# Optimization experiments

Measured on AMD Instinct MI355X. Metric: run time of the kernel, lower is better.

The kernel has to match this reference:

```python
"""Hybrid autoregressive decoder trunk with four interleaved token mixers.

Layer i uses token mixer (i mod 4) alone and is followed by a dense squared-ReLU MLP:
  0: chunked spatial-gating MLP (gMLP style, causal 128x128 position mixing per channel group)
  1: short gated convolution (LFM2 style, B * conv3(C * h))
  2: multi-scale causal pooling (PoolFormer style, windows 2/4/8/16 per channel group)
  3: DSA sparse attention (lightning indexer -> top-k -> gathered MLA-style latent MQA attention)
Pre-RMSNorm before every sub-layer, plain residual adds, final RMSNorm. NoPE.

Inputs: x (BATCH, SEQ, D_MODEL) float32 plus per-layer weights (leading dim = number of
layers of that mixer type). Output: (BATCH, SEQ, D_MODEL).
"""
import jax, jax.numpy as jnp
from jax import lax

D_MODEL = 1024
BATCH = 16
SEQ = 4096
DEPTH = 4

N_MIXERS = 4
EPS = 1e-6
D_FF = 4 * D_MODEL

A_CHUNK = 128
A_GROUPS = 8
A_WIDTH = D_MODEL
A_GDIM = A_WIDTH // A_GROUPS

B_WIDTH = D_MODEL
B_KSIZE = 3

C_WINDOWS = (2, 4, 8, 16)
C_GROUPS = len(C_WINDOWS)
C_GDIM = D_MODEL // C_GROUPS

D_HEADS = 16
D_LAT = 128
D_VDIM = D_MODEL // D_HEADS
D_IDX_HEADS = 8
D_IDX_DIM = 64
D_TOPK_MAX = 256
D_QBLOCK = 128
D_SPLITS = (D_HEADS * D_LAT,
            D_HEADS * D_LAT + D_LAT,
            D_HEADS * D_LAT + D_LAT + D_IDX_HEADS * D_IDX_DIM,
            D_HEADS * D_LAT + D_LAT + D_IDX_HEADS * D_IDX_DIM + D_IDX_DIM)
D_IN_COLS = D_SPLITS[-1] + D_IDX_HEADS


def _type_counts():
    return [sum(1 for i in range(DEPTH) if i % N_MIXERS == m) for m in range(N_MIXERS)]


def rmsnorm(x, g):
    xf = x.astype(jnp.float32)
    y = xf * lax.rsqrt(jnp.mean(xf * xf, axis=-1, keepdims=True) + EPS)
    return (y * g.astype(jnp.float32)).astype(x.dtype)


def mixer_chunked_sgu(h, w_in, v_g, w_s, b_s, w_out):
    bsz, L, _ = h.shape
    z = jax.nn.gelu(h @ w_in)
    u, v = jnp.split(z, 2, axis=-1)
    v = rmsnorm(v, v_g)
    n = L // A_CHUNK
    v = v.reshape(bsz, n, A_CHUNK, A_GROUPS, A_GDIM)
    causal = jnp.tril(jnp.ones((A_CHUNK, A_CHUNK), dtype=bool))
    ws = jnp.where(causal[None], w_s, jnp.zeros_like(w_s)).astype(v.dtype)
    s = jnp.einsum('gts,bnsgc->bntgc', ws, v) + b_s.T.astype(v.dtype)[None, None, :, :, None]
    s = s.reshape(bsz, L, A_WIDTH)
    return (u * s) @ w_out


def mixer_short_conv(h, w_in, conv_w, w_out):
    bg, cg, hv = jnp.split(h @ w_in, 3, axis=-1)
    z = cg * hv
    y = lax.conv_general_dilated(z, conv_w.astype(z.dtype), window_strides=(1,),
                                 padding=[(B_KSIZE - 1, 0)],
                                 dimension_numbers=('NWC', 'WIO', 'NWC'),
                                 feature_group_count=B_WIDTH)
    return (bg * y) @ w_out


def mixer_multiscale_pool(h, w_in, w_grp, scale):
    bsz, L, _ = h.shape
    z = h @ w_in
    zf = z.astype(jnp.float32).reshape(bsz, L, C_GROUPS, C_GDIM)
    cs = jnp.cumsum(zf, axis=1)
    cs = jnp.concatenate([jnp.zeros_like(cs[:, :1]), cs], axis=1)
    t = jnp.arange(L)
    pooled = []
    for g, w in enumerate(C_WINDOWS):
        lo = jnp.maximum(t + 1 - w, 0)
        seg = cs[:, 1:, g] - cs[:, lo, g]
        cnt = (t + 1 - lo).astype(jnp.float32)
        pooled.append(seg / cnt[None, :, None])
    pooled = jnp.stack(pooled, axis=2) - zf
    y = jnp.einsum('blgc,gcd->blgd', pooled.astype(z.dtype), w_grp)
    return y.reshape(bsz, L, D_MODEL) * scale


def mixer_dsa(h, w_in, kv_g, w_uv, w_out):
    bsz, L, _ = h.shape
    topk = min(D_TOPK_MAX, L // 4)
    q, c, qi, ki, wi = jnp.split(h @ w_in, list(D_SPLITS), axis=-1)
    q = q.reshape(bsz, L, D_HEADS, D_LAT)
    c = rmsnorm(c, kv_g)
    qi = qi.reshape(bsz, L, D_IDX_HEADS, D_IDX_DIM)
    wi = wi * (D_IDX_HEADS ** -0.5 * D_IDX_DIM ** -0.5)
    n_blk = L // D_QBLOCK
    key_pos = jnp.arange(L)

    def to_blocks(a):
        return a.reshape(bsz, n_blk, D_QBLOCK, *a.shape[2:]).swapaxes(0, 1)

    def block(args):
        qb, qib, wib, blk = args
        qpos = blk * D_QBLOCK + jnp.arange(D_QBLOCK)
        logits = jnp.einsum('bthd,bsd->bths', qib, ki)
        score = jnp.einsum('bths,bth->bts', jax.nn.relu(logits).astype(jnp.float32),
                           wib.astype(jnp.float32))
        causal = key_pos[None, :] <= qpos[:, None]
        score = jnp.where(causal[None], score, -jnp.inf)
        _, idx = lax.top_k(score, topk)
        kv_sel = jax.vmap(lambda cb, ib: cb[ib])(c, idx)
        valid = idx <= qpos[None, :, None]
        att = jnp.einsum('bthd,btkd->bthk', qb, kv_sel).astype(jnp.float32) * (D_LAT ** -0.5)
        att = jnp.where(valid[:, :, None, :], att, -jnp.inf)
        p = jax.nn.softmax(att, axis=-1).astype(c.dtype)
        return jnp.einsum('bthk,btkd->bthd', p, kv_sel)

    o = lax.map(block, (to_blocks(q), to_blocks(qi), to_blocks(wi), jnp.arange(n_blk)))
    o = o.swapaxes(0, 1).reshape(bsz, L, D_HEADS, D_LAT)
    o = jnp.einsum('blhc,hcv->blhv', o, w_uv).reshape(bsz, L, D_HEADS * D_VDIM)
    return o @ w_out


def channel_mlp(h, w1, w2):
    a = jax.nn.relu(h @ w1)
    return (a * a) @ w2


def setup_inputs(seed: int = 0) -> dict:
    key = jax.random.key(seed)
    ks = iter(jax.random.split(key, 32))
    nA, nB, nC, nD = _type_counts()
    f32 = jnp.float32

    def nrm(shape, scale):
        return jax.random.normal(next(ks), shape, f32) * scale

    def gain(shape):
        return 1.0 + 0.02 * jax.random.normal(next(ks), shape, f32)

    return {
        "x": jax.random.normal(next(ks), (BATCH, SEQ, D_MODEL), f32),
        "norm_mix_g": gain((DEPTH, D_MODEL)),
        "norm_mlp_g": gain((DEPTH, D_MODEL)),
        "final_g": gain((D_MODEL,)),
        "a_w_in": nrm((nA, D_MODEL, 2 * A_WIDTH), D_MODEL ** -0.5),
        "a_v_g": gain((nA, A_WIDTH)),
        "a_w_s": nrm((nA, A_GROUPS, A_CHUNK, A_CHUNK), A_CHUNK ** -0.5),
        "a_b_s": gain((nA, A_GROUPS, A_CHUNK)),
        "a_w_out": nrm((nA, A_WIDTH, D_MODEL), A_WIDTH ** -0.5),
        "b_w_in": nrm((nB, D_MODEL, 3 * B_WIDTH), D_MODEL ** -0.5),
        "b_conv_w": nrm((nB, B_KSIZE, 1, B_WIDTH), B_KSIZE ** -0.5),
        "b_w_out": nrm((nB, B_WIDTH, D_MODEL), B_WIDTH ** -0.5),
        "c_w_in": nrm((nC, D_MODEL, D_MODEL), D_MODEL ** -0.5),
        "c_w_grp": nrm((nC, C_GROUPS, C_GDIM, C_GDIM), C_GDIM ** -0.5),
        "c_scale": gain((nC, D_MODEL)),
        "d_w_in": nrm((nD, D_MODEL, D_IN_COLS), D_MODEL ** -0.5),
        "d_kv_g": gain((nD, D_LAT)),
        "d_w_uv": nrm((nD, D_HEADS, D_LAT, D_VDIM), D_LAT ** -0.5),
        "d_w_out": nrm((nD, D_HEADS * D_VDIM, D_MODEL), (D_HEADS * D_VDIM) ** -0.5),
        "mlp_w1": nrm((DEPTH, D_MODEL, D_FF), D_MODEL ** -0.5),
        "mlp_w2": nrm((DEPTH, D_FF, D_MODEL), D_FF ** -0.5),
    }


def reference(x, norm_mix_g, norm_mlp_g, final_g, a_w_in, a_v_g, a_w_s, a_b_s, a_w_out,
              b_w_in, b_conv_w, b_w_out, c_w_in, c_w_grp, c_scale,
              d_w_in, d_kv_g, d_w_uv, d_w_out, mlp_w1, mlp_w2):
    for i in range(DEPTH):
        m, j = i % N_MIXERS, i // N_MIXERS
        h = rmsnorm(x, norm_mix_g[i])
        if m == 0:
            y = mixer_chunked_sgu(h, a_w_in[j], a_v_g[j], a_w_s[j], a_b_s[j], a_w_out[j])
        elif m == 1:
            y = mixer_short_conv(h, b_w_in[j], b_conv_w[j], b_w_out[j])
        elif m == 2:
            y = mixer_multiscale_pool(h, c_w_in[j], c_w_grp[j], c_scale[j])
        else:
            y = mixer_dsa(h, d_w_in[j], d_kv_g[j], d_w_uv[j], d_w_out[j])
        x = x + y
        x = x + channel_mlp(rmsnorm(x, norm_mlp_g[i]), mlp_w1[i], mlp_w2[i])
    return rmsnorm(x, final_g)
```

## Files before the change

### kernel.hip

```cpp
#include <hip/hip_runtime.h>
#include <hip/hip_cooperative_groups.h>
#include <cstdio>
namespace cg = cooperative_groups;

#ifndef PROBE_DUP
#define PROBE_DUP 0
#endif
#ifndef PROBE_TOPK
#define PROBE_TOPK 0
#endif
#define LAS __attribute__((address_space(3)))
typedef unsigned short bf16_t;
typedef short bf16x8 __attribute__((ext_vector_type(8)));
typedef float f32x4 __attribute__((ext_vector_type(4)));
typedef float f32x2 __attribute__((ext_vector_type(2)));
typedef unsigned u32x4 __attribute__((ext_vector_type(4)));
typedef unsigned u32x2 __attribute__((ext_vector_type(2)));
typedef unsigned short u16x4 __attribute__((ext_vector_type(4)));

constexpr int MTOK = 65536, DM = 1024, SEQ = 4096;
constexpr size_t MiB = 1ull << 20;
constexpr size_t WS_XB = 0;
constexpr size_t WS_BIG = 128 * MiB;
constexpr size_t WS_CN = 640 * MiB;
constexpr size_t WS_IDX = 656 * MiB;
constexpr size_t WS_SS = 800 * MiB;
constexpr size_t WS_BAR = 688 * MiB;
constexpr size_t WS_W = 692 * MiB;
constexpr size_t W_A_IN = WS_W + 0 * MiB, W_A_OUT = WS_W + 4 * MiB, W_A_S = WS_W + 6 * MiB, W_B_IN = WS_W + 7 * MiB, W_B_OUT = WS_W + 13 * MiB,
                 W_C_IN = WS_W + 15 * MiB, W_C_GRP = WS_W + 17 * MiB, W_D_IN = WS_W + 18 * MiB, W_D_COMB = WS_W + 24 * MiB, W_1 = WS_W + 28 * MiB, W_2 = WS_W + 60 * MiB;
constexpr int DSA_LD = 2816;
constexpr int LDS_BYTES = 131072 + 1024;
constexpr int NPHASE = 47;

struct Params {
    const float *x, *norm_mix_g, *norm_mlp_g, *final_g, *a_w_in, *a_v_g, *a_w_s, *a_b_s, *a_w_out, *b_w_in, *b_conv_w, *b_w_out, *c_w_in, *c_w_grp, *c_scale,
        *d_w_in, *d_kv_g, *d_w_uv, *d_w_out, *mlp_w1, *mlp_w2;
    float* out; unsigned char* ws; int ph_lo, ph_hi;
};

__device__ __forceinline__ unsigned cvt_pk_bf16(float lo, float hi) { unsigned r; asm volatile("v_cvt_pk_bf16_f32 %0, %1, %2" : "=v"(r) : "v"(lo), "v"(hi)); return r; }
__device__ __forceinline__ int opaque_tid(int wv) { int l; asm volatile("v_mbcnt_lo_u32_b32 %0, -1, 0\n\tv_mbcnt_hi_u32_b32 %0, -1, %0" : "=v"(l)); return wv * 64 + l; }
__device__ __forceinline__ float bflo(unsigned w) { return __uint_as_float(w << 16); }
__device__ __forceinline__ float bfhi(unsigned w) { return __uint_as_float(w & 0xffff0000u); }
__device__ __forceinline__ float wave_sum(float v) {
#pragma unroll
    for (int o = 32; o; o >>= 1) v += __shfl_xor(v, o);
    return v;
}
__device__ __forceinline__ float sum16(const float* p) { const f32x4 a = *(const f32x4*)p, b = *(const f32x4*)(p + 4), c = *(const f32x4*)(p + 8), d = *(const f32x4*)(p + 12);
    return (((a[0] + a[1]) + (a[2] + a[3])) + ((b[0] + b[1]) + (b[2] + b[3]))) + (((c[0] + c[1]) + (c[2] + c[3])) + ((d[0] + d[1]) + (d[2] + d[3]))); }
__device__ __forceinline__ float xrow16_max(float x) {
    auto s = __builtin_amdgcn_permlane16_swap(__float_as_uint(x), __float_as_uint(x), false, false);
    x = fmaxf(__uint_as_float(s[0]), __uint_as_float(s[1]));
    auto t = __builtin_amdgcn_permlane32_swap(__float_as_uint(x), __float_as_uint(x), false, false);
    return fmaxf(__uint_as_float(t[0]), __uint_as_float(t[1]));
}
__device__ __forceinline__ float xrow16_sum(float x) {
    auto s = __builtin_amdgcn_permlane16_swap(__float_as_uint(x), __float_as_uint(x), false, false);
    x = __uint_as_float(s[0]) + __uint_as_float(s[1]);
    auto t = __builtin_amdgcn_permlane32_swap(__float_as_uint(x), __float_as_uint(x), false, false);
    return __uint_as_float(t[0]) + __uint_as_float(t[1]);
}
__device__ __forceinline__ unsigned off_b(unsigned row, unsigned ch) { return 256u * row + 16u * (ch ^ (((row & 3) << 2) | ((row >> 2) & 3))); }
__device__ __forceinline__ bf16x8 tr_read2(unsigned a0, unsigned a1) {
    u16x4 lo, hi;
    asm volatile("ds_read_b64_tr_b16 %0, %2\n\tds_read_b64_tr_b16 %1, %3\n\ts_waitcnt lgkmcnt(0)" : "=&v"(lo), "=&v"(hi) : "v"(a0), "v"(a1) : "memory");
    bf16x8 r; r[0] = (short)lo[0]; r[1] = (short)lo[1]; r[2] = (short)lo[2]; r[3] = (short)lo[3]; r[4] = (short)hi[0]; r[5] = (short)hi[1]; r[6] = (short)hi[2]; r[7] = (short)hi[3];
    return r;
}
__device__ __forceinline__ void tr_read8(const unsigned (&a)[8], bf16x8 (&r)[4]) {
    u16x4 v0, v1, v2, v3, v4, v5, v6, v7;
    asm volatile("ds_read_b64_tr_b16 %0, %8\n\tds_read_b64_tr_b16 %1, %9\n\tds_read_b64_tr_b16 %2, %10\n\tds_read_b64_tr_b16 %3, %11\n\t"
                 "ds_read_b64_tr_b16 %4, %12\n\tds_read_b64_tr_b16 %5, %13\n\tds_read_b64_tr_b16 %6, %14\n\tds_read_b64_tr_b16 %7, %15\n\ts_waitcnt lgkmcnt(0)"
                 : "=&v"(v0), "=&v"(v1), "=&v"(v2), "=&v"(v3), "=&v"(v4), "=&v"(v5), "=&v"(v6), "=&v"(v7)
                 : "v"(a[0]), "v"(a[1]), "v"(a[2]), "v"(a[3]), "v"(a[4]), "v"(a[5]), "v"(a[6]), "v"(a[7]) : "memory");
    const u16x4 lo[4] = {v0, v2, v4, v6}, hi[4] = {v1, v3, v5, v7};
#pragma unroll
    for (int i = 0; i < 4; ++i) { r[i][0] = (short)lo[i][0]; r[i][1] = (short)lo[i][1]; r[i][2] = (short)lo[i][2]; r[i][3] = (short)lo[i][3]; r[i][4] = (short)hi[i][0]; r[i][5] = (short)hi[i][1]; r[i][6] = (short)hi[i][2]; r[i][7] = (short)hi[i][3]; }
}

namespace pg8 {
constexpr int BM = 256, BK = 64, HALF = 128, HTB = HALF * BK * 2, STAGE_BYTES = 8 * HTB, NXCD = 8, WGM = 8;
__device__ __forceinline__ int lds_byte(int r, int c) { const int st = (r >> 4) * 2 + (c >> 5), rr = r & 15, cc = c & 31, ob = rr * 64 + cc * 2; return st * 1024 + (ob ^ (((ob >> 9) & 1) << 5)); }
__device__ __forceinline__ void stage_rc(int b, int& R, int& C) { const int st = b / 1024, sb = b % 1024, swz = sb ^ (((sb >> 9) & 1) << 5); R = (st >> 1) * 16 + swz / 64; C = (st & 1) * 32 + (swz % 64) / 2; }
__device__ __forceinline__ int perm32(int rho) { const int n = rho >> 4, i = rho & 15; return 8 * (i >> 2) + 4 * n + (i & 3); }
struct Unit { int pm, pn; };
struct Gemm { const bf16_t* A; const bf16_t* Bt; int M, N, K, lda, apn; };
struct StaticOrder {
    int nM, nN, nwg, G, c;
    __device__ void init(int M, int N, int G_, int c_) { nM = M / BM; nN = N / BM; nwg = nM * nN; G = G_; c = c_; }
    __device__ bool next(int i, Unit& u) const {
        const long L = (long)i * G + c; if (L >= nwg) return false;
        int wgid = (int)L; { const int q = nwg / NXCD, r = nwg % NXCD, xcd = wgid % NXCD, off = wgid / NXCD; wgid = (xcd < r ? xcd * (q + 1) : r * (q + 1) + (xcd - r) * q) + off; }
        const int nig = WGM * nN, gid = wgid / nig, fm = gid * WGM, gsz = (nM - fm) < WGM ? (nM - fm) : WGM;
        u.pm = fm + ((wgid % nig) % gsz); u.pn = (wgid % nig) / gsz; return true;
    }
};

__device__ __forceinline__ float gelu_tanh(float x) {
    const float y = 0.7978845608f * (x + 0.044715f * x * x * x);
    const float e = __builtin_amdgcn_exp2f(-2.885390082f * y);
    return x * __builtin_amdgcn_rcpf(1.0f + e);
}
struct EpiAct {
    static constexpr bool PERM = true;
    bf16_t* O; int ldc; const float* ss_in; float* ssv; int ACT;
    __device__ __forceinline__ void operator()(const f32x4 (&acc)[2][2][4][2], const Unit& u, int wr, int wc, int fr, int fq) const {
        const int row0 = u.pm * BM + wr * 64 + fr, col0 = u.pn * BM + wc * 32 + 8 * fq;
        float rsv[2][4];
#pragma unroll
        for (int ai = 0; ai < 2; ++ai)
#pragma unroll
            for (int m = 0; m < 4; ++m) {
                const f32x4 pz = *(const f32x4*)(ss_in + (size_t)(row0 + ai * HALF + m * 16) * 16 + 4 * fq);
// ... 295 lines not shown
    for (size_t it = gtid; it < (size_t)4096 * 128; it += gsz) {
        const int ch = (int)(it & 127) * 8, rb = (int)(it >> 7); const int r0 = rb * 16;
        float w0[8], w1[8], w2[8], zm2[8], zm1[8];
#pragma unroll
        for (int j = 0; j < 8; ++j) { w0[j] = p.b_conv_w[ch + j]; w1[j] = p.b_conv_w[1024 + ch + j]; w2[j] = p.b_conv_w[2048 + ch + j]; zm2[j] = 0.f; zm1[j] = 0.f; }
        const int tpos0 = r0 & (SEQ - 1);
        for (int d = 2; d >= 1; --d) {
            if (tpos0 - d >= 0) {
                const bf16_t* rp = bch + (size_t)(r0 - d) * 3072; const u32x4 c = *(const u32x4*)(rp + 1024 + ch), h = *(const u32x4*)(rp + 2048 + ch);
                float zz[8] = {bflo(c.x) * bflo(h.x), bfhi(c.x) * bfhi(h.x), bflo(c.y) * bflo(h.y), bfhi(c.y) * bfhi(h.y), bflo(c.z) * bflo(h.z), bfhi(c.z) * bfhi(h.z), bflo(c.w) * bflo(h.w), bfhi(c.w) * bfhi(h.w)};
#pragma unroll
                for (int j = 0; j < 8; ++j) { if (d == 2) zm2[j] = zz[j]; else zm1[j] = zz[j]; }
            }
        }
        for (int r4 = r0; r4 < r0 + 16; r4 += 4) {
            u32x4 bq[4], cq[4], hq[4];
#pragma unroll
            for (int k = 0; k < 4; ++k) { const bf16_t* rp = bch + (size_t)(r4 + k) * 3072; bq[k] = *(const u32x4*)(rp + ch); cq[k] = *(const u32x4*)(rp + 1024 + ch); hq[k] = *(const u32x4*)(rp + 2048 + ch); }
#pragma unroll
            for (int k = 0; k < 4; ++k) {
                const u32x4 b = bq[k], c = cq[k], h = hq[k];
                float zz[8] = {bflo(c.x) * bflo(h.x), bfhi(c.x) * bfhi(h.x), bflo(c.y) * bflo(h.y), bfhi(c.y) * bfhi(h.y), bflo(c.z) * bflo(h.z), bfhi(c.z) * bfhi(h.z), bflo(c.w) * bflo(h.w), bfhi(c.w) * bfhi(h.w)};
                float bb[8] = {bflo(b.x), bfhi(b.x), bflo(b.y), bfhi(b.y), bflo(b.z), bfhi(b.z), bflo(b.w), bfhi(b.w)};
                float o[8];
#pragma unroll
                for (int j = 0; j < 8; ++j) { o[j] = bb[j] * (w0[j] * zm2[j] + w1[j] * zm1[j] + w2[j] * zz[j]); zm2[j] = zm1[j]; zm1[j] = zz[j]; }
                u32x4 w; w.x = cvt_pk_bf16(o[0], o[1]); w.y = cvt_pk_bf16(o[2], o[3]); w.z = cvt_pk_bf16(o[4], o[5]); w.w = cvt_pk_bf16(o[6], o[7]);
                *(u32x4*)(gated + (size_t)(r4 + k) * 1024 + ch) = w;
            }
        }
    }
}

__device__ __forceinline__ void ld8(const bf16_t* ptr, float (&f)[8]) {
    const u32x4 v = *(const u32x4*)ptr; f[0] = bflo(v.x); f[1] = bfhi(v.x); f[2] = bflo(v.y); f[3] = bfhi(v.y); f[4] = bflo(v.z); f[5] = bfhi(v.z); f[6] = bflo(v.w); f[7] = bfhi(v.w);
}
__device__ void phase_pool(const Params& p, int wv) {
    unsigned char* ws = p.ws; const bf16_t* z = (const bf16_t*)(ws + WS_BIG); bf16_t* pooled = (bf16_t*)(ws + WS_BIG + 128 * MiB);
    const size_t gtid = (size_t)blockIdx.x * 512 + opaque_tid(wv), gsz = (size_t)gridDim.x * 512;
    for (size_t it = gtid; it < (size_t)2048 * 128; it += gsz) {
        const int lane = (int)(it & 63), wv = (int)(it >> 6), chunk = (wv & 3) * 32 + (lane & 31), rb = (wv >> 2) * 2 + (lane >> 5);
        const int ch = chunk * 8, w = 2 << (ch >> 8), r0 = rb * 32;
        float S[8];
#pragma unroll
        for (int j = 0; j < 8; ++j) S[j] = 0.f;
        const int tpos0 = r0 & (SEQ - 1);
        for (int d = 1; d <= w; ++d) {
            if (tpos0 - d >= 0) { float f[8]; ld8(z + (size_t)(r0 - d) * 1024 + ch, f);
#pragma unroll
                for (int j = 0; j < 8; ++j) S[j] += f[j]; }
        }
        for (int r4 = r0; r4 < r0 + 32; r4 += 4) {
            u32x4 fa[4], oa[4];
#pragma unroll
            for (int k = 0; k < 4; ++k) { const int r = r4 + k; fa[k] = *(const u32x4*)(z + (size_t)r * 1024 + ch);
                const int rr = ((r & (SEQ - 1)) - w >= 0) ? r - w : r; oa[k] = *(const u32x4*)(z + (size_t)rr * 1024 + ch); }
#pragma unroll
            for (int k = 0; k < 4; ++k) {
                const int r = r4 + k, tpos = r & (SEQ - 1);
                float f[8] = {bflo(fa[k].x), bfhi(fa[k].x), bflo(fa[k].y), bfhi(fa[k].y), bflo(fa[k].z), bfhi(fa[k].z), bflo(fa[k].w), bfhi(fa[k].w)};
#pragma unroll
                for (int j = 0; j < 8; ++j) S[j] += f[j];
                if (tpos - w >= 0) { float o[8] = {bflo(oa[k].x), bfhi(oa[k].x), bflo(oa[k].y), bfhi(oa[k].y), bflo(oa[k].z), bfhi(oa[k].z), bflo(oa[k].w), bfhi(oa[k].w)};
#pragma unroll
                    for (int j = 0; j < 8; ++j) S[j] -= o[j]; }
                const int cnt = (tpos + 1 < w) ? tpos + 1 : w; const float inv = 1.0f / (float)cnt;
                u32x4 o; o.x = cvt_pk_bf16(S[0] * inv - f[0], S[1] * inv - f[1]); o.y = cvt_pk_bf16(S[2] * inv - f[2], S[3] * inv - f[3]);
                o.z = cvt_pk_bf16(S[4] * inv - f[4], S[5] * inv - f[5]); o.w = cvt_pk_bf16(S[6] * inv - f[6], S[7] * inv - f[7]);
                *(u32x4*)(pooled + (size_t)r * 1024 + ch) = o;
            }
        }
    }
}

__device__ __forceinline__ int cnt_ge8(const unsigned* v, unsigned cand) {
    unsigned long long m0, m1, m2, m3, m4, m5, m6, m7;
    asm("v_cmp_le_u32_e64 %0, %8, %9\n\tv_cmp_le_u32_e64 %1, %8, %10\n\tv_cmp_le_u32_e64 %2, %8, %11\n\tv_cmp_le_u32_e64 %3, %8, %12\n\t"
        "v_cmp_le_u32_e64 %4, %8, %13\n\tv_cmp_le_u32_e64 %5, %8, %14\n\tv_cmp_le_u32_e64 %6, %8, %15\n\tv_cmp_le_u32_e64 %7, %8, %16"
        : "=&s"(m0), "=&s"(m1), "=&s"(m2), "=&s"(m3), "=&s"(m4), "=&s"(m5), "=&s"(m6), "=&s"(m7)
        : "s"(cand), "v"(v[0]), "v"(v[1]), "v"(v[2]), "v"(v[3]), "v"(v[4]), "v"(v[5]), "v"(v[6]), "v"(v[7]));
    return (__builtin_popcountll(m0) + __builtin_popcountll(m1)) + (__builtin_popcountll(m2) + __builtin_popcountll(m3)) +
           (__builtin_popcountll(m4) + __builtin_popcountll(m5)) + (__builtin_popcountll(m6) + __builtin_popcountll(m7));
}
__device__ void phase_topk(const Params& p, LAS unsigned char* lds, int wv) {
    unsigned char* ws = p.ws;
    const int tid = opaque_tid(wv), lane = tid & 63, wave = __builtin_amdgcn_readfirstlane(tid >> 6), g4 = lane >> 4, l15 = lane & 15;
    const bf16_t* din = (const bf16_t*)(ws + WS_BIG); bf16_t* cn = (bf16_t*)(ws + WS_CN); unsigned short* idx = (unsigned short*)(ws + WS_IDX);
    LAS unsigned short* S16 = (LAS unsigned short*)lds;
    constexpr int SROW = 4112;
    { const float kg0 = p.d_kv_g[2 * lane], kg1 = p.d_kv_g[2 * lane + 1];
      for (int row4 = (blockIdx.x * 8 + wave) * 4; row4 < MTOK; row4 += gridDim.x * 32) {
        unsigned raw[4];
#pragma unroll
        for (int j = 0; j < 4; ++j) raw[j] = *(const unsigned*)(din + (size_t)(row4 + j) * DSA_LD + 2048 + 2 * lane);
#pragma unroll
        for (int j = 0; j < 4; ++j) { const float a = bflo(raw[j]), b = bfhi(raw[j]);
            const float sq = wave_sum(a * a + b * b); const float rs = rsqrtf(sq * (1.0f / 128.0f) + 1e-6f);
            *(unsigned*)(cn + (size_t)(row4 + j) * 128 + 2 * lane) = cvt_pk_bf16(a * rs * kg0, b * rs * kg1); }
      } }
    for (int unit = blockIdx.x; unit < 4096; unit += gridDim.x) {
        const int pi = (unit / (2 * (int)gridDim.x)) * (int)gridDim.x + (unit % (int)gridDim.x), hi = (unit / (int)gridDim.x) & 1;
        const int b = pi >> 7, cc = pi & 127, qt = hi ? 255 - cc : cc, qpos0 = qt * 16; const size_t rowq0 = (size_t)b * SEQ + qpos0;
        bf16x8 Aq[8][2]; float wv[8][4];
#pragma unroll
        for (int pr = 0; pr < 8; ++pr) {
            const int qg = pr >> 1, hh = pr & 1;
            const bf16_t* base = din + (rowq0 + 4 * qg + (l15 >> 2)) * DSA_LD + 2176 + (4 * hh + (l15 & 3)) * 64;
            Aq[pr][0] = *(const bf16x8*)(base + 8 * g4); Aq[pr][1] = *(const bf16x8*)(base + 32 + 8 * g4);
            const u32x2 wr = *(const u32x2*)(din + (rowq0 + 4 * qg + g4) * DSA_LD + 2752 + 4 * hh);
            wv[pr][0] = bflo(wr.x) * 0.04419417382f; wv[pr][1] = bfhi(wr.x) * 0.04419417382f; wv[pr][2] = bflo(wr.y) * 0.04419417382f; wv[pr][3] = bfhi(wr.y) * 0.04419417382f;
        }
        const int nkt = (qpos0 + 15) / 16 + 1;
        {
        bf16x8 B0[4], B1[4], N0[4], N1[4];
#pragma unroll
        for (int j = 0; j < 4; ++j) { const int kt = (wave + 8 * j < nkt) ? wave + 8 * j : 0;
            const bf16_t* kb = din + ((size_t)b * SEQ + 16 * kt + l15) * DSA_LD + 2688;
            B0[j] = *(const bf16x8*)(kb + 8 * g4); B1[j] = *(const bf16x8*)(kb + 32 + 8 * g4); }
        for (int kt0 = wave; kt0 < nkt; kt0 += 32) {
#pragma unroll
            for (int j = 0; j < 4; ++j) { const int kt = (kt0 + 32 + 8 * j < nkt) ? kt0 + 32 + 8 * j : 0;
                const bf16_t* kb = din + ((size_t)b * SEQ + 16 * kt + l15) * DSA_LD + 2688;
                N0[j] = *(const bf16x8*)(kb + 8 * g4); N1[j] = *(const bf16x8*)(kb + 32 + 8 * g4); }
#pragma unroll
            for (int j = 0; j < 4; ++j) {
                const int kt = kt0 + 8 * j;
                if (kt < nkt) {
#pragma unroll
                    for (int qg = 0; qg < 4; ++qg) {
                        float part = 0.f;
#pragma unroll
                        for (int hh = 0; hh < 2; ++hh) {
                            const int pr = 2 * qg + hh;
                            f32x4 c = (f32x4){0.f, 0.f, 0.f, 0.f};
                            c = __builtin_amdgcn_mfma_f32_16x16x32_bf16(Aq[pr][0], B0[j], c, 0, 0, 0);
                            c = __builtin_amdgcn_mfma_f32_16x16x32_bf16(Aq[pr][1], B1[j], c, 0, 0, 0);
                            part += (fmaxf(c[0], 0.f) * wv[pr][0] + fmaxf(c[1], 0.f) * wv[pr][1]) + (fmaxf(c[2], 0.f) * wv[pr][2] + fmaxf(c[3], 0.f) * wv[pr][3]);
                        }
                        const _Float16 hsc = (_Float16)(part + 0.0f);
                        S16[(4 * qg + g4) * SROW + 16 * kt + l15] = __builtin_bit_cast(unsigned short, hsc);
                    }
                }
            }
#pragma unroll
            for (int j = 0; j < 4; ++j) { B0[j] = N0[j]; B1[j] = N1[j]; }
        }
        }
        __syncthreads();
        for (int qi2 = 0; qi2 < 2; ++qi2) {
            const int ql = wave + 8 * qi2;
            const int qpos = qpos0 + ql, n = qpos + 1; unsigned short* out = idx + (rowq0 + ql) * 256;
            if (n <= 256) {
#pragma unroll
                for (int i = 0; i < 4; ++i) { const int j = lane + 64 * i; out[j] = (unsigned short)(j < n ? j : 0xFFFF); }
            } else {
                unsigned u[64];
                const int ni = (n + 63) >> 6;
#pragma unroll
                for (int blk = 0; blk < 8; ++blk) {
                    if (blk * 8 < ni) {
#pragma unroll
                        for (int i = blk * 8; i < blk * 8 + 8; ++i) { const int key = lane + 64 * i; unsigned bits = S16[ql * SROW + key]; bits ^= (bits & 0x8000u) ? 0xFFFFu : 0x8000u; u[i] = key < n ? bits : 0u; }
                    } else {
#pragma unroll
                        for (int i = blk * 8; i < blk * 8 + 8; ++i) u[i] = 0u;
                    }
                }
                unsigned T = 0u;
                for (int bit = 15; bit >= 0; --bit) {
                    const unsigned cand = __builtin_amdgcn_readfirstlane(T | (1u << bit)); int cnt = 0;
#pragma unroll
                    for (int blk = 0; blk < 8; ++blk) {
                        if (blk * 8 < ni) cnt += cnt_ge8(&u[blk * 8], cand);
                    }
                    if (cnt >= 256) T = cand;
                }
                int G = 0;
#pragma unroll
                for (int i = 0; i < 64; ++i) G += __popcll(__ballot(u[i] > T));
                const int need = 256 - G; int base = 0, tie_seen = 0;
                const unsigned long long ltmask = (1ull << lane) - 1ull;
#pragma unroll
                for (int blk = 0; blk < 8; ++blk) {
                    if (blk * 8 < ni) {
#pragma unroll
                        for (int i = blk * 8; i < blk * 8 + 8; ++i) {
                            const bool gt = u[i] > T, eq = u[i] == T;
                            const unsigned long long meq = __ballot(eq);
                            const bool sel = gt || (eq && (tie_seen + __popcll(meq & ltmask)) < need);
                            const unsigned long long msel = __ballot(sel);
                            if (sel) out[base + __popcll(msel & ltmask)] = (unsigned short)(lane + 64 * i);
                            base += __popcll(msel); tie_seen += __popcll(meq);
                        }
                    }
                }
            }
        }
        __syncthreads();
    }
}

__device__ void phase_attn(const Params& p, LAS unsigned char* lds, bool dry, int wv) {
    unsigned char* ws = p.ws;
    const int tid = opaque_tid(wv), lane = tid & 63, wave = __builtin_amdgcn_readfirstlane(tid >> 6), g4 = lane >> 4, l15 = lane & 15, q = l15 >> 2, pp = lane & 3;
    bf16_t* din = (bf16_t*)(ws + WS_BIG); const bf16_t* cn = (const bf16_t*)(ws + WS_CN); const unsigned short* idx = (const unsigned short*)(ws + WS_IDX);
    LAS unsigned char* wl = lds + wave * 8192; const unsigned wbase = (unsigned)(size_t)(unsigned char*)lds + wave * 8192;
    const float scale = 0.08838834764f;
    for (int Q = blockIdx.x * 8 + wave; Q < MTOK; Q += gridDim.x * 8) {
        const int b = Q >> 12, qpos = Q & (SEQ - 1); const int nvalid = qpos + 1 < 256 ? qpos + 1 : 256;
        bf16_t* qrow = din + (size_t)Q * DSA_LD;
        bf16x8 Bq[4];
#pragma unroll
        for (int s = 0; s < 4; ++s) Bq[s] = *(const bf16x8*)(qrow + l15 * 128 + 32 * s + 8 * g4);
        f32x4 O[8];
#pragma unroll
        for (int mt = 0; mt < 8; ++mt) O[mt] = (f32x4){0.f, 0.f, 0.f, 0.f};
        float mrun = -1e30f, lrun = 0.f;
        unsigned kid[16];
#pragma unroll
        for (int i = 0; i < 16; ++i) { const int slot = i * 16 + l15; const unsigned v = idx[(size_t)Q * 256 + slot]; kid[i] = slot < nvalid ? v : 0u; }
        bf16x8 A[2][4], An[2][4];
#pragma unroll
        for (int tl = 0; tl < 2; ++tl) { const bf16_t* crow = cn + ((size_t)b * SEQ + kid[tl]) * 128;
#pragma unroll
            for (int s = 0; s < 4; ++s) A[tl][s] = *(const bf16x8*)(crow + 32 * s + 8 * g4); }
#pragma unroll
        for (int ck = 0; ck < 8; ++ck) {
            if (ck * 32 < nvalid) {
                if (ck < 7) {
#pragma unroll
                    for (int tl = 0; tl < 2; ++tl) { const bf16_t* crow = cn + ((size_t)b * SEQ + kid[(ck < 7 ? ck + 1 : ck) * 2 + tl]) * 128;
#pragma unroll
                        for (int s = 0; s < 4; ++s) An[tl][s] = *(const bf16x8*)(crow + 32 * s + 8 * g4); }
                }
                f32x4 S0 = (f32x4){0.f, 0.f, 0.f, 0.f}, S1 = (f32x4){0.f, 0.f, 0.f, 0.f};
#pragma unroll
                for (int s = 0; s < 4; ++s) { S0 = __builtin_amdgcn_mfma_f32_16x16x32_bf16(A[0][s], Bq[s], S0, 0, 0, 0); S1 = __builtin_amdgcn_mfma_f32_16x16x32_bf16(A[1][s], Bq[s], S1, 0, 0, 0); }
#pragma unroll
                for (int tl = 0; tl < 2; ++tl)
#pragma unroll
                    for (int s = 0; s < 4; ++s) *(LAS bf16x8*)(wl + off_b(16 * tl + l15, 4 * s + g4)) = A[tl][s];
                float sv[8];
#pragma unroll
                for (int j = 0; j < 4; ++j) { const int s0 = ck * 32 + 4 * g4 + j; sv[j] = s0 < nvalid ? S0[j] * scale : -1e30f; sv[4 + j] = (s0 + 16) < nvalid ? S1[j] * scale : -1e30f; }
                float cm = fmaxf(fmaxf(fmaxf(sv[0], sv[1]), fmaxf(sv[2], sv[3])), fmaxf(fmaxf(sv[4], sv[5]), fmaxf(sv[6], sv[7])));
                cm = xrow16_max(cm);
                const float mn = fmaxf(mrun, cm), alpha = __expf(mrun - mn);
                float pv[8], ps = 0.f;
#pragma unroll
                for (int j = 0; j < 8; ++j) { pv[j] = __expf(sv[j] - mn); ps += pv[j]; }
                lrun = lrun * alpha + ps; mrun = mn;
#pragma unroll
                for (int mt = 0; mt < 8; ++mt) O[mt] *= alpha;
                union { u32x4 u; bf16x8 h; } Pb;
                Pb.u.x = cvt_pk_bf16(pv[0], pv[1]); Pb.u.y = cvt_pk_bf16(pv[2], pv[3]); Pb.u.z = cvt_pk_bf16(pv[4], pv[5]); Pb.u.w = cvt_pk_bf16(pv[6], pv[7]);
                asm volatile("s_waitcnt lgkmcnt(0)" ::: "memory");
#pragma unroll
                for (int mb = 0; mb < 2; ++mb) {
                    unsigned ad[8]; bf16x8 Av[4];
#pragma unroll
                    for (int i = 0; i < 4; ++i) { const int mt = 4 * mb + i;
                        ad[2 * i] = wbase + off_b(4 * g4 + q, 2 * mt + (pp >> 1)) + 8 * (pp & 1); ad[2 * i + 1] = wbase + off_b(16 + 4 * g4 + q, 2 * mt + (pp >> 1)) + 8 * (pp & 1); }
                    tr_read8(ad, Av);
#pragma unroll
                    for (int i = 0; i < 4; ++i) O[4 * mb + i] = __builtin_amdgcn_mfma_f32_16x16x32_bf16(Av[i], Pb.h, O[4 * mb + i], 0, 0, 0);
                }
                if (ck < 7) {
#pragma unroll
                    for (int tl = 0; tl < 2; ++tl)
#pragma unroll
                        for (int s = 0; s < 4; ++s) A[tl][s] = An[tl][s];
                }
            }
        }
// ... 61 lines not shown
        if (nloc == 0u) { xcd_barrier_complete(bar, b.x, nloc, nx); b.st[0] = nloc; b.st[1] = nx; }
        const unsigned old = xb_add(&bar[XB_XSUB(b.x)], 1u);
        const unsigned gen = old / nloc;
        if (old + 1u == (gen + 1u) * nloc) {
            __builtin_amdgcn_fence(__ATOMIC_RELEASE, "agent");
            asm volatile("s_waitcnt vmcnt(0)" ::: "memory");
            const unsigned og = xb_add(&bar[XB_TOP], 1u);
            const unsigned tg = og / nx;
            if (og + 1u == (tg + 1u) * nx) xb_add(&bar[XB_TOPGEN], 1u);
            else XB_SPIN(xb_ld(&bar[XB_TOPGEN]) == tg, bar);
            __builtin_amdgcn_fence(__ATOMIC_ACQUIRE, "agent");
            xb_add(&bar[XB_XGEN(b.x)], 1u);
            asm volatile("s_waitcnt vmcnt(0)" ::: "memory");
        } else {
            XB_SPIN(xb_ld(&bar[XB_XGEN(b.x)]) == gen, bar);
            __builtin_amdgcn_fence(__ATOMIC_ACQUIRE, "agent");
            asm volatile("s_waitcnt vmcnt(0)" ::: "memory");
        }
    }
    __syncthreads();
}

enum { K_PRO = 0, K_GACT, K_GRES, K_SGU, K_CONV, K_POOL, K_TOPK, K_ATTN, K_FINAL };
struct PhaseDesc { int kind, act, lda, apn, N, K, ldc, ss_idx, m0, M; size_t a_off, w_off; };
__device__ __forceinline__ PhaseDesc mk_act(int act, size_t w_off, int N, int ss_idx) { PhaseDesc d{}; d.kind = K_GACT; d.act = act; d.lda = 1024; d.apn = 0; d.N = N; d.K = 1024; d.ldc = N; d.ss_idx = ss_idx; d.m0 = 0; d.M = MTOK; d.a_off = WS_XB; d.w_off = w_off; return d; }
__device__ __forceinline__ PhaseDesc mk_res(size_t a_off, int lda, int apn, size_t w_off, int K, int ss_idx) { PhaseDesc d{}; d.kind = K_GRES; d.lda = lda; d.apn = apn; d.N = 1024; d.K = K; d.ss_idx = ss_idx; d.m0 = 0; d.M = MTOK; d.a_off = a_off; d.w_off = w_off; return d; }
__device__ __forceinline__ PhaseDesc mk_kind(int kind) { PhaseDesc d{}; d.kind = kind; return d; }
constexpr int MLP_Q = 4, MQ = MTOK / MLP_Q;
__device__ __forceinline__ PhaseDesc mk_mlp(int l, int j) {
    const int q = j >> 1;
    if ((j & 1) == 0) { PhaseDesc d = mk_act(2, W_1 + (size_t)l * 8 * MiB, 4096, 2 * l + 1); d.m0 = q * MQ; d.M = MQ; d.a_off = WS_XB + (size_t)q * MQ * 1024 * 2; return d; }
    PhaseDesc d = mk_res(WS_BIG, 4096, 0, W_2 + (size_t)l * 8 * MiB, 4096, 2 * l + 2); d.m0 = q * MQ; d.M = MQ; return d;
}
__device__ __forceinline__ PhaseDesc phase_desc(int ph) {
    if (ph >= 4 && ph < 12) return mk_mlp(0, ph - 4);
    if (ph >= 15 && ph < 23) return mk_mlp(1, ph - 15);
    if (ph >= 26 && ph < 34) return mk_mlp(2, ph - 26);
    if (ph >= 38 && ph < 46) return mk_mlp(3, ph - 38);
    switch (ph) {
    case 0: return mk_kind(K_PRO);
    case 1: return mk_act(1, W_A_IN, 2048, 0);
    case 2: return mk_kind(K_SGU);
    case 3: return mk_res(WS_BIG + 256 * MiB, 1024, 0, W_A_OUT, 1024, 1);
    case 12: return mk_act(0, W_B_IN, 3072, 2);
    case 13: return mk_kind(K_CONV);
    case 14: return mk_res(WS_BIG + 384 * MiB, 1024, 0, W_B_OUT, 1024, 3);
    case 23: return mk_act(0, W_C_IN, 1024, 4);
    case 24: return mk_kind(K_POOL);
    case 25: return mk_res(WS_BIG + 128 * MiB, 1024, 512, W_C_GRP, 256, 5);
    case 34: return mk_act(0, W_D_IN, DSA_LD, 6);
    case 35: return mk_kind(K_TOPK);
    case 36: return mk_kind(K_ATTN);
    case 37: return mk_res(WS_BIG, DSA_LD, 0, W_D_COMB, 2048, 7);
    default: return mk_kind(K_FINAL);
    }
}

__device__ __forceinline__ void run_phase(int ph, const Params& p, LAS unsigned char* lds, bool dry, int wv) {
    const PhaseDesc d = phase_desc(ph);
    unsigned char* ws = p.ws; float* ss = (float*)(ws + WS_SS);
    if (d.kind == K_GACT || d.kind == K_GRES) {
        pg8::Gemm g; g.A = (const bf16_t*)(ws + d.a_off); g.Bt = (const bf16_t*)(ws + d.w_off); g.M = d.M; g.N = d.N; g.K = d.K; g.lda = d.lda; g.apn = d.apn;
        pg8::StaticOrder S; S.init(d.M, d.N, gridDim.x, blockIdx.x);
        if (d.kind == K_GACT) { pg8::EpiAct E; E.O = (bf16_t*)(ws + WS_BIG); E.ldc = d.ldc; E.ss_in = ss + ((size_t)d.ss_idx * MTOK + d.m0) * 16; E.ssv = ss + (size_t)9 * MTOK * 16; E.ACT = d.act; pg8::gemm_phase(lds, g, S, E, wv); }
        else { pg8::EpiResid E; E.xb = (bf16_t*)(ws + WS_XB) + (size_t)d.m0 * DM; E.ss_out = ss + ((size_t)d.ss_idx * MTOK + d.m0) * 16; pg8::gemm_phase(lds, g, S, E, wv); }
    }
    else if (d.kind == K_PRO) phase_prologue(p, lds, wv);
    else if (d.kind == K_SGU) phase_sgu(p, lds, wv);
    else if (d.kind == K_CONV) phase_conv(p, wv);
    else if (d.kind == K_POOL) phase_pool(p, wv);
    else if (d.kind == K_TOPK) phase_topk(p, lds, wv);
    else if (d.kind == K_ATTN) phase_attn(p, lds, dry, wv);
    else phase_final(p, wv);
}

__global__ void __launch_bounds__(512, 2) fwd_megakernel(Params p) {
    extern __shared__ __attribute__((aligned(16))) unsigned char lds_raw[];
    LAS unsigned char* lds = (LAS unsigned char*)lds_raw;
    const int wv = __builtin_amdgcn_readfirstlane((int)threadIdx.x >> 6);
    volatile LAS unsigned* bst = (volatile LAS unsigned*)(lds + 131584);
    XcdBarrier xbar; xbar.bar = (unsigned*)(p.ws + WS_BAR); xbar.x = 0; xbar.st = bst;
    if (p.ph_hi - p.ph_lo > 1) {
        if (threadIdx.x == 0) { bst[0] = 0u; bst[1] = 0u; }
        __syncthreads();
        xbar = xcd_barrier_post((unsigned*)(p.ws + WS_BAR), bst, threadIdx.x == 0);
    }
    for (int ph = p.ph_lo; ph < p.ph_hi; ++ph) {
#if PROBE_DUP
        const int reps = ((PROBE_DUP >> ph) & 1) ? 2 : 1;
        for (int r = 0; r < reps; ++r) { run_phase(ph, p, lds, r + 1 < reps, wv); if (r + 1 < reps) cg::this_grid().sync(); }
#else
        run_phase(ph, p, lds, false, wv);
#endif
        if (ph + 1 < p.ph_hi) { if (ph == p.ph_lo) cg::this_grid().sync(); else xcd_barrier(xbar, opaque_tid(wv) == 0); }
    }
}

#ifndef MK_MULTI
#define MK_MULTI 0
#endif

extern "C" void kernel_launch(void* const* d_in, const int* in_sizes, int n_in, void* d_out, int out_size, void* d_ws, size_t ws_size, hipStream_t stream) {
    static int grid = 0;
    if (grid == 0) {
        int dev = 0, cus = 0, per_cu = 0;
        hipGetDevice(&dev);
        hipDeviceGetAttribute(&cus, hipDeviceAttributeMultiprocessorCount, dev);
        if (hipFuncSetAttribute((const void*)fwd_megakernel, hipFuncAttributeMaxDynamicSharedMemorySize, LDS_BYTES) != hipSuccess) { fprintf(stderr, "hipFuncSetAttribute failed\n"); grid = -1; return; }
        if (hipOccupancyMaxActiveBlocksPerMultiprocessor(&per_cu, (const void*)fwd_megakernel, 512, LDS_BYTES) != hipSuccess || per_cu < 1) { fprintf(stderr, "occupancy query: %d\n", per_cu); per_cu = 1; }
        (void)hipGetLastError();
        grid = cus * (per_cu > 1 ? 1 : per_cu);
        if (ws_size < 840 * MiB) { fprintf(stderr, "workspace too small\n"); grid = -1; return; }
    }
    if (grid < 0) return;
    Params p{};
    const float** pp = (const float**)&p;
    for (int i = 0; i < 21; ++i) pp[i] = (const float*)d_in[i];
    p.out = (float*)d_out; p.ws = (unsigned char*)d_ws;
#if MK_MULTI
    for (int ph = 0; ph < NPHASE; ++ph) {
        p.ph_lo = ph; p.ph_hi = ph + 1;
        hipLaunchKernelGGL(fwd_megakernel, dim3(grid), dim3(512), LDS_BYTES, stream, p);
    }
#else
    p.ph_lo = 0; p.ph_hi = NPHASE;
    if (hipMemsetAsync((unsigned char*)d_ws + WS_BAR, 0, XCD_BAR_WORDS * 4, stream) != hipSuccess) { fprintf(stderr, "barrier memset failed\n"); return; }
    void* args[] = {&p};
    hipError_t e = hipLaunchCooperativeKernel((const void*)fwd_megakernel, dim3(grid), dim3(512), args, LDS_BYTES, stream);
    if (e != hipSuccess) fprintf(stderr, "cooperative launch failed: %s (grid %d)\n", hipGetErrorString(e), grid);
#endif
}
```

Before: 8.872 ms.

## Replace bitwise radix top-k threshold search with two-pass LDS histogram select

The per-query top-256 threshold search used to run 16 rounds of bitwise binary search, each counting candidates across all 64 registers with ballots. It now builds a 256-bin LDS histogram on the high byte of each key, then a second histogram on the low byte within the selected bin, and finds both bins with a wave prefix scan. Separately, the barrier-word memset moves from a host-side hipMemsetAsync into the kernel (block 0 zeroes it before the first grid sync), and the top-k unit mapping gains a fallback for grids that do not tile evenly. This costs extra LDS per block and LDS atomic traffic, and the change in barrier initialisation ordering carries a correctness risk.

```diff
diff --git a/kernel.hip b/kernel.hip
--- a/kernel.hip
+++ b/kernel.hip
@@ -5,6 +5,9 @@
 
 #ifndef PROBE_DUP
 #define PROBE_DUP 0
+#endif
+#ifndef TOPK_HIST
+#define TOPK_HIST 1
 #endif
 #ifndef PROBE_TOPK
 #define PROBE_TOPK 0
@@ -30,7 +33,7 @@
 constexpr size_t W_A_IN = WS_W + 0 * MiB, W_A_OUT = WS_W + 4 * MiB, W_A_S = WS_W + 6 * MiB, W_B_IN = WS_W + 7 * MiB, W_B_OUT = WS_W + 13 * MiB,
                  W_C_IN = WS_W + 15 * MiB, W_C_GRP = WS_W + 17 * MiB, W_D_IN = WS_W + 18 * MiB, W_D_COMB = WS_W + 24 * MiB, W_1 = WS_W + 28 * MiB, W_2 = WS_W + 60 * MiB;
 constexpr int DSA_LD = 2816;
-constexpr int LDS_BYTES = 131072 + 1024;
+constexpr int LDS_BYTES = 131072 + 1024 + 8192;
 constexpr int NPHASE = 47;
 
 struct Params {
@@ -492,6 +495,22 @@
     return (__builtin_popcountll(m0) + __builtin_popcountll(m1)) + (__builtin_popcountll(m2) + __builtin_popcountll(m3)) +
            (__builtin_popcountll(m4) + __builtin_popcountll(m5)) + (__builtin_popcountll(m6) + __builtin_popcountll(m7));
 }
+__device__ __forceinline__ void hist_find(LAS unsigned* hist, int lane, int target, int& bin, int& above) {
+    const u32x4 h = *(LAS u32x4*)(hist + 4 * lane);
+    const int tot = (int)(h.x + h.y + h.z + h.w);
+    int suf = tot;
+#pragma unroll
+    for (int o = 1; o < 64; o <<= 1) { const int t = __shfl_down(suf, o); if (lane + o < 64) suf += t; }
+    const int excl = suf - tot;
+    const bool mine = (excl < target) && (suf >= target);
+    int b, ab, c = excl;
+    if (c + (int)h.w >= target) { b = 3; ab = c; } else { c += (int)h.w;
+        if (c + (int)h.z >= target) { b = 2; ab = c; } else { c += (int)h.z;
+            if (c + (int)h.y >= target) { b = 1; ab = c; } else { c += (int)h.y; b = 0; ab = c; } } }
+    const unsigned long long m = __ballot(mine);
+    const int src = m ? (int)__ffsll((long long)m) - 1 : 0;
+    bin = __builtin_amdgcn_readlane(4 * lane + b, src); above = __builtin_amdgcn_readlane(ab, src);
+}
 __device__ void phase_topk(const Params& p, LAS unsigned char* lds, int wv) {
     unsigned char* ws = p.ws;
     const int tid = opaque_tid(wv), lane = tid & 63, wave = __builtin_amdgcn_readfirstlane(tid >> 6), g4 = lane >> 4, l15 = lane & 15;
@@ -509,7 +528,8 @@
             *(unsigned*)(cn + (size_t)(row4 + j) * 128 + 2 * lane) = cvt_pk_bf16(a * rs * kg0, b * rs * kg1); }
       } }
     for (int unit = blockIdx.x; unit < 4096; unit += gridDim.x) {
-        const int pi = (unit / (2 * (int)gridDim.x)) * (int)gridDim.x + (unit % (int)gridDim.x), hi = (unit / (int)gridDim.x) & 1;
+        const bool tiled = (4096 % (2 * (int)gridDim.x)) == 0;
+        const int pi = tiled ? (unit / (2 * (int)gridDim.x)) * (int)gridDim.x + (unit % (int)gridDim.x) : (unit >> 1), hi = tiled ? (unit / (int)gridDim.x) & 1 : (unit & 1);
         const int b = pi >> 7, cc = pi & 127, qt = hi ? 255 - cc : cc, qpos0 = qt * 16; const size_t rowq0 = (size_t)b * SEQ + qpos0;
         bf16x8 Aq[8][2]; float wv[8][4];
 #pragma unroll
@@ -560,6 +580,7 @@
         for (int qi2 = 0; qi2 < 2; ++qi2) {
             const int ql = wave + 8 * qi2;
             const int qpos = qpos0 + ql, n = qpos + 1; unsigned short* out = idx + (rowq0 + ql) * 256;
+            int lk = lane; asm volatile("" : "+v"(lk));
             if (n <= 256) {
 #pragma unroll
                 for (int i = 0; i < 4; ++i) { const int j = lane + 64 * i; out[j] = (unsigned short)(j < n ? j : 0xFFFF); }
@@ -570,12 +591,36 @@
                 for (int blk = 0; blk < 8; ++blk) {
                     if (blk * 8 < ni) {
 #pragma unroll
-                        for (int i = blk * 8; i < blk * 8 + 8; ++i) { const int key = lane + 64 * i; unsigned bits = S16[ql * SROW + key]; bits ^= (bits & 0x8000u) ? 0xFFFFu : 0x8000u; u[i] = key < n ? bits : 0u; }
+                        for (int i = blk * 8; i < blk * 8 + 8; ++i) { const int key = lk + 64 * i; unsigned bits = S16[ql * SROW + key]; bits ^= (bits & 0x8000u) ? 0xFFFFu : 0x8000u; u[i] = key < n ? bits : 0u; }
                     } else {
 #pragma unroll
                         for (int i = blk * 8; i < blk * 8 + 8; ++i) u[i] = 0u;
                     }
                 }
+#if TOPK_HIST
+                LAS unsigned* hist = (LAS unsigned*)(lds + 131600 + wave * 1024);
+                int b1, above1, b2, above2;
+                *(LAS u32x4*)(hist + 4 * lane) = (u32x4){0u, 0u, 0u, 0u};
+#pragma unroll
+                for (int blk = 0; blk < 8; ++blk) {
+                    if (blk * 8 < ni) {
+#pragma unroll
+                        for (int i = blk * 8; i < blk * 8 + 8; ++i) (void)__hip_atomic_fetch_add(hist + (u[i] >> 8), 1u, __ATOMIC_RELAXED, __HIP_MEMORY_SCOPE_WORKGROUP);
+                    }
+                }
+                hist_find(hist, lane, 256, b1, above1);
+                *(LAS u32x4*)(hist + 4 * lane) = (u32x4){0u, 0u, 0u, 0u};
+#pragma unroll
+                for (int blk = 0; blk < 8; ++blk) {
+                    if (blk * 8 < ni) {
+#pragma unroll
+                        for (int i = blk * 8; i < blk * 8 + 8; ++i) { if ((int)(u[i] >> 8) == b1) (void)__hip_atomic_fetch_add(hist + (u[i] & 255u), 1u, __ATOMIC_RELAXED, __HIP_MEMORY_SCOPE_WORKGROUP); }
+                    }
+                }
+                hist_find(hist, lane, 256 - above1, b2, above2);
+                const unsigned T = ((unsigned)b1 << 8) | (unsigned)b2;
+                const int G = above1 + above2;
+#else
                 unsigned T = 0u;
                 for (int bit = 15; bit >= 0; --bit) {
                     const unsigned cand = __builtin_amdgcn_readfirstlane(T | (1u << bit)); int cnt = 0;
@@ -588,6 +633,7 @@
                 int G = 0;
 #pragma unroll
                 for (int i = 0; i < 64; ++i) G += __popcll(__ballot(u[i] > T));
+#endif
                 const int need = 256 - G; int base = 0, tie_seen = 0;
                 const unsigned long long ltmask = (1ull << lane) - 1ull;
 #pragma unroll
@@ -599,7 +645,7 @@
                             const unsigned long long meq = __ballot(eq);
                             const bool sel = gt || (eq && (tie_seen + __popcll(meq & ltmask)) < need);
                             const unsigned long long msel = __ballot(sel);
-                            if (sel) out[base + __popcll(msel & ltmask)] = (unsigned short)(lane + 64 * i);
+                            if (sel) out[base + __popcll(msel & ltmask)] = (unsigned short)(lk + 64 * i);
                             base += __popcll(msel); tie_seen += __popcll(meq);
                         }
                     }
@@ -827,8 +873,8 @@
     XcdBarrier xbar; xbar.bar = (unsigned*)(p.ws + WS_BAR); xbar.x = 0; xbar.st = bst;
     if (p.ph_hi - p.ph_lo > 1) {
         if (threadIdx.x == 0) { bst[0] = 0u; bst[1] = 0u; }
+        if (blockIdx.x == 0) { unsigned* bw = (unsigned*)(p.ws + WS_BAR); for (int i = threadIdx.x; i < XCD_BAR_WORDS; i += 512) bw[i] = 0u; }
         __syncthreads();
-        xbar = xcd_barrier_post((unsigned*)(p.ws + WS_BAR), bst, threadIdx.x == 0);
     }
     for (int ph = p.ph_lo; ph < p.ph_hi; ++ph) {
 #if PROBE_DUP
@@ -837,7 +883,10 @@
 #else
         run_phase(ph, p, lds, false, wv);
 #endif
-        if (ph + 1 < p.ph_hi) { if (ph == p.ph_lo) cg::this_grid().sync(); else xcd_barrier(xbar, opaque_tid(wv) == 0); }
+        if (ph + 1 < p.ph_hi) {
+            if (ph == p.ph_lo) { cg::this_grid().sync(); xbar = xcd_barrier_post((unsigned*)(p.ws + WS_BAR), bst, opaque_tid(wv) == 0); }
+            else xcd_barrier(xbar, opaque_tid(wv) == 0);
+        }
     }
 }
 
@@ -869,7 +918,6 @@
     }
 #else
     p.ph_lo = 0; p.ph_hi = NPHASE;
-    if (hipMemsetAsync((unsigned char*)d_ws + WS_BAR, 0, XCD_BAR_WORDS * 4, stream) != hipSuccess) { fprintf(stderr, "barrier memset failed\n"); return; }
     void* args[] = {&p};
     hipError_t e = hipLaunchCooperativeKernel((const void*)fwd_megakernel, dim3(grid), dim3(512), args, LDS_BYTES, stream);
     if (e != hipSuccess) fprintf(stderr, "cooperative launch failed: %s (grid %d)\n", hipGetErrorString(e), grid);
```

After: 8.754 ms. Within noise of the previous version (-1.3%).
